# Kernel tuning notes

Measured on AMD Instinct MI355X. Metric: run time of the kernel, lower is better.

Reference implementation:

```python
"""Hybrid chunk-causal streaming encoder: one inference step for two request groups that share weights.

Layer pattern (DEPTH = 4): even layers run mixers A (chunked gMLP spatial gating, 8 heads) and
B (multi-scale trailing pooling, 4 channel groups) as parallel head groups behind one combined
input projection and one output projection. Odd layers run C (Conformer convolution module) and
D (short gated width-3 convolution) the same way. Every layer is followed by a squared-ReLU MLP.
Pre-RMSNorm before each sub-layer, plain residual adds, final RMSNorm.

Inputs:
  x_prompt      (BATCH, SEQ, D_MODEL)          first SEQ frames of BATCH new streams (positions 0..SEQ-1)
  x_sample      (DEC_BATCH, DEC_SEQ, D_MODEL)  next frames of running streams (positions PAST_LEN..)
  state_pool    (N_EVEN, DEC_BATCH, 15, B_WIDTH)  last 15 pooling-input rows per even layer
  state_conv_c  (N_ODD, DEC_BATCH, 30, C_WIDTH)   last 30 GLU-output rows (width-31 conv) per odd layer
  state_conv_d  (N_ODD, DEC_BATCH, 2, D_WIDTH)    last 2 gated rows (width-3 conv) per odd layer
  followed by all weights.

Output tuple:
  y_prompt        (BATCH, SEQ, D_MODEL)
  y_sample        (DEC_BATCH, DEC_SEQ, D_MODEL)
  new_pool_p      (N_EVEN, BATCH, 15, B_WIDTH)
  new_conv_c_p    (N_ODD, BATCH, 30, C_WIDTH)
  new_conv_d_p    (N_ODD, BATCH, 2, D_WIDTH)
  new_a_v_s       (N_EVEN, DEC_BATCH, DEC_SEQ, A_WIDTH)  normalised v rows of the new 128-block
  new_pool_s      (N_EVEN, DEC_BATCH, 15, B_WIDTH)
  new_conv_c_s    (N_ODD, DEC_BATCH, 30, C_WIDTH)
  new_conv_d_s    (N_ODD, DEC_BATCH, 2, D_WIDTH)
"""
import jax, jax.numpy as jnp
from jax import lax

D_MODEL = 1024
BATCH = 2
SEQ = 8192
DEPTH = 4
DEC_BATCH = 32
DEC_SEQ = 64
PAST_LEN = 4096

CHUNK = 64
N_EVEN = DEPTH - DEPTH // 2
N_ODD = DEPTH // 2
A_HEADS = 8
A_HEAD_DIM = D_MODEL // 16
A_WIDTH = A_HEADS * A_HEAD_DIM
A_BLOCK = 128
POOL_WINDOWS = (2, 4, 8, 16)
B_GROUPS = len(POOL_WINDOWS)
B_GROUP_DIM = D_MODEL // 8
B_WIDTH = B_GROUPS * B_GROUP_DIM
POOL_HIST = max(POOL_WINDOWS) - 1
C_WIDTH = D_MODEL // 2
C_KERNEL = 31
D_WIDTH = D_MODEL // 2
D_KERNEL = 3
EVEN_IN = 2 * A_WIDTH + B_WIDTH
ODD_IN = 2 * C_WIDTH + 3 * D_WIDTH
MIX_WIDTH = A_WIDTH + B_WIDTH
D_FF = 4 * D_MODEL
EPS = 1e-6


def rms_norm(x, g):
    xf = x.astype(jnp.float32)
    y = xf * lax.rsqrt(jnp.mean(xf * xf, axis=-1, keepdims=True) + EPS)
    return (y * g.astype(jnp.float32)).astype(x.dtype)


def layer_norm(x, g, b):
    xf = x.astype(jnp.float32)
    mu = jnp.mean(xf, axis=-1, keepdims=True)
    xc = xf - mu
    y = xc * lax.rsqrt(jnp.mean(xc * xc, axis=-1, keepdims=True) + EPS)
    return (y * g.astype(jnp.float32) + b.astype(jnp.float32)).astype(x.dtype)


def causal_dwconv(x_ext, w):
    c = w.shape[1]
    return lax.conv_general_dilated(
        x_ext, w[:, None, :].astype(x_ext.dtype), window_strides=(1,), padding="VALID",
        dimension_numbers=("NWC", "WIO", "NWC"), feature_group_count=c)


def chunk_gating(u, v, w_s, b_s):
    n, t = v.shape[0], v.shape[1]
    nb = -(-t // A_BLOCK)
    pad = nb * A_BLOCK - t
    vp = jnp.pad(v, ((0, 0), (0, pad), (0, 0), (0, 0))).reshape(n, nb, A_BLOCK, A_HEADS, A_HEAD_DIM)
    cidx = jnp.arange(A_BLOCK) // CHUNK
    mask = (cidx[None, :] <= cidx[:, None]).astype(w_s.dtype)
    mixed = jnp.einsum("hij,nbjhc->nbihc", w_s * mask[None], vp)
    mixed = mixed + b_s.T[None, None, :, :, None]
    mixed = mixed.reshape(n, nb * A_BLOCK, A_HEADS, A_HEAD_DIM)[:, :t]
    return u * mixed


def multiscale_pool(xb_ext, pos0):
    n, te, _ = xb_ext.shape
    t = te - POOL_HIST
    xf = xb_ext.astype(jnp.float32)
    csum = jnp.concatenate([jnp.zeros((n, 1, B_WIDTH), jnp.float32), jnp.cumsum(xf, axis=1)], axis=1)
    pos = pos0 + jnp.arange(t)
    outs = []
    for g, w in enumerate(POOL_WINDOWS):
        cg = csum[..., g * B_GROUP_DIM:(g + 1) * B_GROUP_DIM]
        end = cg[:, POOL_HIST + 1:POOL_HIST + 1 + t]
        start = cg[:, POOL_HIST + 1 - w:POOL_HIST + 1 - w + t]
        cnt = jnp.minimum(w, pos + 1).astype(jnp.float32)[None, :, None]
        outs.append((end - start) / cnt)
    return jnp.concatenate(outs, axis=-1) - xf[:, POOL_HIST:]


def even_mixer(h, pos0, hist_pool, w_in, w_out, a_w_s, a_b_s, a_ln_g, a_ln_b, b_pool_w, b_scale):
    n, t, _ = h.shape
    z = h @ w_in
    a = jax.nn.gelu(z[..., :2 * A_WIDTH])
    u = a[..., :A_WIDTH]
    v = layer_norm(a[..., A_WIDTH:], a_ln_g, a_ln_b)
    ya = chunk_gating(u.reshape(n, t, A_HEADS, A_HEAD_DIM), v.reshape(n, t, A_HEADS, A_HEAD_DIM),
                      a_w_s, a_b_s).reshape(n, t, A_WIDTH)
    xb_ext = jnp.concatenate([hist_pool.astype(z.dtype), z[..., 2 * A_WIDTH:]], axis=1)
    pooled = multiscale_pool(xb_ext, pos0).astype(h.dtype).reshape(n, t, B_GROUPS, B_GROUP_DIM)
    yb = jnp.einsum("ntgc,gcd->ntgd", pooled, b_pool_w).reshape(n, t, B_WIDTH) * b_scale
    y = jnp.concatenate([ya, yb], axis=-1) @ w_out
    return y, v, xb_ext[:, -POOL_HIST:]


def odd_mixer(h, hist_c, hist_d, w_in, w_out, c_conv_w, c_conv_b, c_ln_g, c_ln_b, d_conv_w):
    z = h @ w_in
    c_in = z[..., :C_WIDTH] * jax.nn.sigmoid(z[..., C_WIDTH:2 * C_WIDTH])
    c_ext = jnp.concatenate([hist_c.astype(z.dtype), c_in], axis=1)
    c = causal_dwconv(c_ext, c_conv_w) + c_conv_b
    c = jax.nn.silu(layer_norm(c, c_ln_g, c_ln_b))
    o = 2 * C_WIDTH
    gate_b = z[..., o:o + D_WIDTH]
    gate_c = z[..., o + D_WIDTH:o + 2 * D_WIDTH]
    xt = z[..., o + 2 * D_WIDTH:]
    d_ext = jnp.concatenate([hist_d.astype(z.dtype), gate_c * xt], axis=1)
    d = gate_b * causal_dwconv(d_ext, d_conv_w)
    y = jnp.concatenate([c, d], axis=-1) @ w_out
    return y, c_ext[:, -(C_KERNEL - 1):], d_ext[:, -(D_KERNEL - 1):]


def trunk(x, pos0, hist_pool, hist_c, hist_d, norm_mix_g, norm_ffn_g, final_norm_g,
          w_in_even, w_out_even, a_w_s, a_b_s, a_ln_g, a_ln_b, b_pool_w, b_scale,
          w_in_odd, w_out_odd, c_conv_w, c_conv_b, c_ln_g, c_ln_b, d_conv_w, w_ff1, w_ff2):
    vs, pools, cs, ds = [], [], [], []
    for layer in range(DEPTH):
        i = layer // 2
        h = rms_norm(x, norm_mix_g[layer])
        if layer % 2 == 0:
            y, v_rows, pool_rows = even_mixer(h, pos0, hist_pool[i], w_in_even[i], w_out_even[i],
                                              a_w_s[i], a_b_s[i], a_ln_g[i], a_ln_b[i],
                                              b_pool_w[i], b_scale[i])
            vs.append(v_rows)
            pools.append(pool_rows)
        else:
            y, c_rows, d_rows = odd_mixer(h, hist_c[i], hist_d[i], w_in_odd[i], w_out_odd[i],
                                          c_conv_w[i], c_conv_b[i], c_ln_g[i], c_ln_b[i], d_conv_w[i])
            cs.append(c_rows)
            ds.append(d_rows)
        x = x + y
        h = rms_norm(x, norm_ffn_g[layer])
        x = x + jnp.square(jax.nn.relu(h @ w_ff1[layer])) @ w_ff2[layer]
    return rms_norm(x, final_norm_g), jnp.stack(vs), jnp.stack(pools), jnp.stack(cs), jnp.stack(ds)


def setup_inputs(seed: int = 0) -> dict:
    key = jax.random.key(seed)
    ks = jax.random.split(key, 32)
    f32 = jnp.float32

    def nrm(k, shape, scale):
        return jax.random.normal(k, shape, f32) * scale

    return {
        "x_prompt": nrm(ks[0], (BATCH, SEQ, D_MODEL), 1.0),
        "x_sample": nrm(ks[1], (DEC_BATCH, DEC_SEQ, D_MODEL), 1.0),
        "state_pool": nrm(ks[2], (N_EVEN, DEC_BATCH, POOL_HIST, B_WIDTH), 1.0),
        "state_conv_c": nrm(ks[3], (N_ODD, DEC_BATCH, C_KERNEL - 1, C_WIDTH), 0.5),
        "state_conv_d": nrm(ks[4], (N_ODD, DEC_BATCH, D_KERNEL - 1, D_WIDTH), 1.0),
        "norm_mix_g": 1.0 + nrm(ks[5], (DEPTH, D_MODEL), 0.05),
        "norm_ffn_g": 1.0 + nrm(ks[6], (DEPTH, D_MODEL), 0.05),
        "final_norm_g": 1.0 + nrm(ks[7], (D_MODEL,), 0.05),
        "w_in_even": nrm(ks[8], (N_EVEN, D_MODEL, EVEN_IN), D_MODEL ** -0.5),
        "w_out_even": nrm(ks[9], (N_EVEN, MIX_WIDTH, D_MODEL), 0.5 * MIX_WIDTH ** -0.5),
        "a_w_s": nrm(ks[10], (N_EVEN, A_HEADS, A_BLOCK, A_BLOCK), A_BLOCK ** -0.5),
        "a_b_s": 1.0 + nrm(ks[11], (N_EVEN, A_HEADS, A_BLOCK), 0.05),
        "a_ln_g": 1.0 + nrm(ks[12], (N_EVEN, A_WIDTH), 0.05),
        "a_ln_b": nrm(ks[13], (N_EVEN, A_WIDTH), 0.02),
        "b_pool_w": nrm(ks[14], (N_EVEN, B_GROUPS, B_GROUP_DIM, B_GROUP_DIM), B_GROUP_DIM ** -0.5),
        "b_scale": 1.0 + nrm(ks[15], (N_EVEN, B_WIDTH), 0.1),
        "w_in_odd": nrm(ks[16], (N_ODD, D_MODEL, ODD_IN), D_MODEL ** -0.5),
        "w_out_odd": nrm(ks[17], (N_ODD, MIX_WIDTH, D_MODEL), 0.5 * MIX_WIDTH ** -0.5),
        "c_conv_w": nrm(ks[18], (N_ODD, C_KERNEL, C_WIDTH), C_KERNEL ** -0.5),
        "c_conv_b": nrm(ks[19], (N_ODD, C_WIDTH), 0.02),
        "c_ln_g": 1.0 + nrm(ks[20], (N_ODD, C_WIDTH), 0.05),
        "c_ln_b": nrm(ks[21], (N_ODD, C_WIDTH), 0.02),
        "d_conv_w": nrm(ks[22], (N_ODD, D_KERNEL, D_WIDTH), D_KERNEL ** -0.5),
        "w_ff1": nrm(ks[23], (DEPTH, D_MODEL, D_FF), D_MODEL ** -0.5),
        "w_ff2": nrm(ks[24], (DEPTH, D_FF, D_MODEL), 0.5 * D_FF ** -0.5),
    }


def reference(x_prompt, x_sample, state_pool, state_conv_c, state_conv_d,
              norm_mix_g, norm_ffn_g, final_norm_g,
              w_in_even, w_out_even, a_w_s, a_b_s, a_ln_g, a_ln_b, b_pool_w, b_scale,
              w_in_odd, w_out_odd, c_conv_w, c_conv_b, c_ln_g, c_ln_b, d_conv_w, w_ff1, w_ff2):
    nb = x_prompt.shape[0]
    dt = x_prompt.dtype
    zero_pool = jnp.zeros((N_EVEN, nb, POOL_HIST, B_WIDTH), dt)
    zero_c = jnp.zeros((N_ODD, nb, C_KERNEL - 1, C_WIDTH), dt)
    zero_d = jnp.zeros((N_ODD, nb, D_KERNEL - 1, D_WIDTH), dt)
    y_prompt, _, new_pool_p, new_conv_c_p, new_conv_d_p = trunk(
        x_prompt, 0, zero_pool, zero_c, zero_d, norm_mix_g, norm_ffn_g, final_norm_g,
        w_in_even, w_out_even, a_w_s, a_b_s, a_ln_g, a_ln_b, b_pool_w, b_scale,
        w_in_odd, w_out_odd, c_conv_w, c_conv_b, c_ln_g, c_ln_b, d_conv_w, w_ff1, w_ff2)
    y_sample, new_a_v_s, new_pool_s, new_conv_c_s, new_conv_d_s = trunk(
        x_sample, PAST_LEN, state_pool, state_conv_c, state_conv_d, norm_mix_g, norm_ffn_g, final_norm_g,
        w_in_even, w_out_even, a_w_s, a_b_s, a_ln_g, a_ln_b, b_pool_w, b_scale,
        w_in_odd, w_out_odd, c_conv_w, c_conv_b, c_ln_g, c_ln_b, d_conv_w, w_ff1, w_ff2)
    return (y_prompt, y_sample, new_pool_p, new_conv_c_p, new_conv_d_p,
            new_a_v_s, new_pool_s, new_conv_c_s, new_conv_d_s)
```

## Files before the change

### kernel.hip

```cpp
#include <hip/hip_runtime.h>
#include <hip/hip_cooperative_groups.h>
#include <cstdio>
#include <cstdint>
#ifndef PROBE_SYNC2
#define PROBE_SYNC2 0
#define PROBE_MIX2 0
#define PROBE_CVT2 0
#define PROBE_FF1X2 0
#define PROBE_IN2 0
#define PROBE_OUT2 0
#define PROBE_FF2X2 0
#endif
namespace pg8 {
#define PG8_LAS __attribute__((address_space(3)))
typedef unsigned short bf16_t;
typedef short bf16x8 __attribute__((ext_vector_type(8)));
typedef float f32x4 __attribute__((ext_vector_type(4)));
typedef unsigned u32x4 __attribute__((ext_vector_type(4)));
constexpr int BM = 256, BK = 64, HALF = 128, HTB = HALF * BK * 2  , STAGE_BYTES = 8 * HTB, NXCD = 8, WGM = 8;

__host__ __device__ __forceinline__ int lds_byte(int r, int c) { const int st = (r >> 4) * 2 + (c >> 5), rr = r & 15, cc = c & 31, ob = rr * 64 + cc * 2; return st * 1024 + (ob ^ (((ob >> 9) & 1) << 5)); }
__host__ __device__ __forceinline__ void stage_rc(int b, int& R, int& C) { const int st = b / 1024, sb = b % 1024, swz = sb ^ (((sb >> 9) & 1) << 5); R = (st >> 1) * 16 + swz / 64; C = (st & 1) * 32 + (swz % 64) / 2; }
__host__ __device__ __forceinline__ int perm32(int rho) { const int n = rho >> 4, i = rho & 15; return 8 * (i >> 2) + 4 * n + (i & 3); }

struct Unit { int pm, pn, kt0, nkt, split; };
struct Gemm { const bf16_t* A; const bf16_t* Bt; int M, N, K; };

template <int NN> struct StaticOrderT {
    static constexpr int nM = 72, nN = NN, nwg = nM * nN, nkt_unused = 0;
    int G, c, nkt;
    __host__ __device__ void init(int K, int G_, int c_) { G = G_; c = c_; nkt = K / BK; }
    __host__ __device__ static void tile_of(int L, Unit& u) {
        static_assert(nwg % NXCD == 0 && nM % WGM == 0, "order constants");
        const int q = nwg / NXCD, xcd = L % NXCD, off = L / NXCD, wgid = xcd * q + off;
        const int nig = WGM * nN, gid = wgid / nig, fm = gid * WGM;
        u.pm = fm + ((wgid % nig) % WGM); u.pn = (wgid % nig) / WGM; }
    __host__ __device__ bool next(int i, Unit& u) const {
        const int L = i * G + c; if (L >= nwg) return false;
        tile_of(L, u); u.kt0 = 0; u.nkt = nkt; u.split = -1; return true;
    }
    __device__ __forceinline__ void a_ready(const Unit&) const {}
    __device__ __forceinline__ void done(const Unit&) const {}
};
constexpr int NS = 4;
struct TailOrder256 : StaticOrderT<4> {
    __host__ __device__ bool next(int i, Unit& u) const {
        const bool has_tail = c < 32 * NS, tail_now = has_tail && i == 0, full_now = has_tail ? (i == 1) : (i == 0);
        if (!(tail_now || full_now)) return false;
        tile_of(tail_now ? 256 + c / NS : c, u);
        u.nkt = tail_now ? nkt / NS : nkt; u.split = tail_now ? c % NS : -1; u.kt0 = tail_now ? (c % NS) * (nkt / NS) : 0;
        return true;
    }
};
__device__ __forceinline__ unsigned cvt_pk_bf16(float lo, float hi) { unsigned r; asm volatile("v_cvt_pk_bf16_f32 %0, %1, %2" : "=v"(r) : "v"(lo), "v"(hi)); return r; }
typedef float f32x2 __attribute__((ext_vector_type(2)));
constexpr float NORM_EPS = 1e-6f;
constexpr size_t EPI_WS_XB = (size_t)26 << 20, EPI_WS_SS = (size_t)206 << 20, EPI_WS_PART = (size_t)218 << 20, EPI_WS_CNT = (size_t)250 << 20;
typedef float f32x2e __attribute__((ext_vector_type(2)));
__device__ __forceinline__ float gelu_tanh(float v) {
    const float z = v * (1.0f + 0.044715f * v * v) * (-1.5957691216f * 1.4426950409f);
    return v * __builtin_amdgcn_rcpf(1.0f + __builtin_amdgcn_exp2f(z));
}
__device__ __forceinline__ float sigm(float g) { return __builtin_amdgcn_rcpf(1.0f + __builtin_amdgcn_exp2f(g * -1.4426950409f)); }
__device__ __forceinline__ float row_rstd(const float* ss, int row, int fq) {
    const f32x4 sp = *(const f32x4*)(ss + (size_t)row * 16 + fq * 4); float sr = (sp[0] + sp[1]) + (sp[2] + sp[3]); sr += __shfl_xor(sr, 16); sr += __shfl_xor(sr, 32);
    return __builtin_amdgcn_rsqf(sr * (1.0f / 1024.0f) + NORM_EPS);
}
__device__ __forceinline__ void row_rstd8(const float* ss, int row0, int fq, float (&rs)[2][4]) {
    f32x4 sp[2][4];
#pragma unroll
    for (int ai = 0; ai < 2; ++ai)
#pragma unroll
        for (int m = 0; m < 4; ++m) sp[ai][m] = *(const f32x4*)(ss + (size_t)(row0 + ai * HALF + m * 16) * 16 + fq * 4);
    asm volatile("" ::: "memory");
#pragma unroll
    for (int ai = 0; ai < 2; ++ai)
#pragma unroll
        for (int m = 0; m < 4; ++m) { float sr = (sp[ai][m][0] + sp[ai][m][1]) + (sp[ai][m][2] + sp[ai][m][3]); sr += __shfl_xor(sr, 16); sr += __shfl_xor(sr, 32);
            rs[ai][m] = __builtin_amdgcn_rsqf(sr * (1.0f / 1024.0f) + NORM_EPS); }
}
template <int MODE> struct EpiAct {
    static constexpr bool PERM = true, AFTER_DRAIN = false;
    bf16_t* O; int ldc; const float* ss; float* vst;
    __device__ __forceinline__ void operator()(f32x4 (&acc)[2][2][4][2], const Unit& u, int wr, int wc, int fr_, int fq_, int wid, int lane_) const {
        int fr = fr_, fq = fq_, lane = lane_; asm volatile("" : "+v"(fr), "+v"(fq), "+v"(lane));
        const int row0 = u.pm * BM + wr * 64 + fr, col0 = u.pn * BM + wc * 32 + 8 * fq;
        const bool act = (MODE == 0) && (u.pn < 4); const bool st = (MODE == 0) && (u.pn == 2 || u.pn == 3);
        float rsv[2][4]; row_rstd8(ss, row0, fq, rsv);
#pragma unroll
        for (int ai = 0; ai < 2; ++ai)
#pragma unroll
            for (int m = 0; m < 4; ++m) { const int row = row0 + ai * HALF + m * 16; const float rs = rsv[ai][m];
                bf16_t* rowp = O + (size_t)row * ldc + col0; float s1 = 0.f, s2 = 0.f;
#pragma unroll
                for (int bj = 0; bj < 2; ++bj) { f32x4 v0 = acc[ai][bj][m][0] * rs, v1 = acc[ai][bj][m][1] * rs;
                    if (MODE == 0) { if (act) {
#pragma unroll
                        for (int e = 0; e < 4; ++e) { v0[e] = gelu_tanh(v0[e]); v1[e] = gelu_tanh(v1[e]); } }
                        if (st) { s1 += (v0[0] + v0[1]) + (v0[2] + v0[3]) + (v1[0] + v1[1]) + (v1[2] + v1[3]);
                                  s2 += (v0[0] * v0[0] + v0[1] * v0[1]) + (v0[2] * v0[2] + v0[3] * v0[3]) + (v1[0] * v1[0] + v1[1] * v1[1]) + (v1[2] * v1[2] + v1[3] * v1[3]); } }
                    if (MODE == 2) {
#pragma unroll
                        for (int e = 0; e < 4; ++e) { const float a = fmaxf(v0[e], 0.f), b = fmaxf(v1[e], 0.f); v0[e] = a * a; v1[e] = b * b; } }
                    u32x4 w; w.x = cvt_pk_bf16(v0[0], v0[1]); w.y = cvt_pk_bf16(v0[2], v0[3]); w.z = cvt_pk_bf16(v1[0], v1[1]); w.w = cvt_pk_bf16(v1[2], v1[3]);
                    *(u32x4*)(rowp + bj * HALF) = w; }
                if (MODE == 0) { if (st) { s1 += __shfl_xor(s1, 16); s1 += __shfl_xor(s1, 32); s2 += __shfl_xor(s2, 16); s2 += __shfl_xor(s2, 32);
                    if (fq == 0) *(f32x2e*)(vst + (size_t)row * 16 + ((u.pn - 2) * 4 + wc) * 2) = (f32x2e){s1, s2}; } } }
    }
};
struct EpiOdd {
    static constexpr bool PERM = true, AFTER_DRAIN = false;
    bf16_t* O; const float* ss;
    __device__ __forceinline__ void operator()(f32x4 (&acc)[2][2][4][2], const Unit& u, int wr, int wc, int fr_, int fq_, int wid, int lane_) const {
        int fr = fr_, fq = fq_, lane = lane_; asm volatile("" : "+v"(fr), "+v"(fq), "+v"(lane));
        const int row0 = u.pm * BM + wr * 64 + fr, cin = wc * 32 + 8 * fq;
        const int mode = u.pn < 4 ? 0 : (u.pn < 8 ? 1 : 2);
        const int cbase = mode == 0 ? 128 * u.pn : (mode == 1 ? 1024 + 128 * (u.pn - 4) : 512 + 256 * (u.pn - 8));
        float rsv[2][4]; row_rstd8(ss, row0, fq, rsv);
#pragma unroll
        for (int ai = 0; ai < 2; ++ai)
#pragma unroll
            for (int m = 0; m < 4; ++m) { const int row = row0 + ai * HALF + m * 16; const float rs = rsv[ai][m];
                bf16_t* rowp = O + (size_t)row * 1536 + cbase + cin;
                f32x4 a0 = acc[ai][0][m][0] * rs, a1 = acc[ai][0][m][1] * rs, b0 = acc[ai][1][m][0] * rs, b1 = acc[ai][1][m][1] * rs;
                if (mode == 2) {
                    u32x4 w; w.x = cvt_pk_bf16(a0[0], a0[1]); w.y = cvt_pk_bf16(a0[2], a0[3]); w.z = cvt_pk_bf16(a1[0], a1[1]); w.w = cvt_pk_bf16(a1[2], a1[3]); *(u32x4*)rowp = w;
                    u32x4 x; x.x = cvt_pk_bf16(b0[0], b0[1]); x.y = cvt_pk_bf16(b0[2], b0[3]); x.z = cvt_pk_bf16(b1[0], b1[1]); x.w = cvt_pk_bf16(b1[2], b1[3]); *(u32x4*)(rowp + HALF) = x;
                } else {
                    if (mode == 0) {
#pragma unroll
                        for (int e = 0; e < 4; ++e) { b0[e] = sigm(b0[e]); b1[e] = sigm(b1[e]); } }
                    a0 = a0 * b0; a1 = a1 * b1;
                    u32x4 w; w.x = cvt_pk_bf16(a0[0], a0[1]); w.y = cvt_pk_bf16(a0[2], a0[3]); w.z = cvt_pk_bf16(a1[0], a1[1]); w.w = cvt_pk_bf16(a1[2], a1[3]); *(u32x4*)rowp = w;
                } }
    }
};
struct EpiRes {
    static constexpr bool PERM = true, AFTER_DRAIN = false;
    float* X; unsigned char* wsb; int use;
#if PROBE_OUT2 || PROBE_FF2X2
    int dry;
#endif
    __device__ __forceinline__ void operator()(f32x4 (&acc)[2][2][4][2], const Unit& u, int wr, int wc, int fr_, int fq_, int wid, int lane_) const {
        int fr = fr_, fq = fq_, lane = lane_; asm volatile("" : "+v"(fr), "+v"(fq), "+v"(lane));
#if PROBE_OUT2 || PROBE_FF2X2
        if (dry) return;
#endif
        if (u.split >= 0) {
            typedef unsigned long long u64;
            const int s = u.split, tt = (int)blockIdx.x / NS; float* part = (float*)(wsb + EPI_WS_PART); unsigned* cnt = (unsigned*)(wsb + EPI_WS_CNT) + use * 256 + tt * 8 + wid;
            u64* P = (u64*)(part + (((size_t)tt * NS + s) * 8 + wid) * 8192) + lane * 2;
#pragma unroll
            for (int q = 0; q < 4; ++q) if (q != s) {
#pragma unroll
                for (int mm = 0; mm < 2; ++mm)
#pragma unroll
                    for (int bj = 0; bj < 2; ++bj)
#pragma unroll
                        for (int n = 0; n < 2; ++n) { const f32x4 v = acc[q >> 1][bj][2 * (q & 1) + mm][n]; u64* p = P + (q * 8 + (mm * 2 + bj) * 2 + n) * 128;
                            __hip_atomic_store(p, ((u64)__float_as_uint(v[1]) << 32) | __float_as_uint(v[0]), __ATOMIC_RELAXED, __HIP_MEMORY_SCOPE_AGENT);
                            __hip_atomic_store(p + 1, ((u64)__float_as_uint(v[3]) << 32) | __float_as_uint(v[2]), __ATOMIC_RELAXED, __HIP_MEMORY_SCOPE_AGENT); } }
            asm volatile("s_waitcnt vmcnt(0)" ::: "memory");
            if (lane == 0) (void)__hip_atomic_fetch_add(cnt, 1u, __ATOMIC_RELAXED, __HIP_MEMORY_SCOPE_AGENT);
            { unsigned spins = 0;
              while ((unsigned)__builtin_amdgcn_readfirstlane((int)__hip_atomic_load(cnt, __ATOMIC_RELAXED, __HIP_MEMORY_SCOPE_AGENT)) < (unsigned)NS) { __builtin_amdgcn_s_sleep(2); if (++spins > (1u << 22)) break; } }
#pragma unroll
            for (int q = 0; q < 4; ++q) if (q == s) {
#pragma unroll
                for (int mm = 0; mm < 2; ++mm)
#pragma unroll
                    for (int bj = 0; bj < 2; ++bj)
#pragma unroll
                        for (int n = 0; n < 2; ++n) { const int ro = (q * 8 + (mm * 2 + bj) * 2 + n) * 128; f32x4 sum = (f32x4){0.f, 0.f, 0.f, 0.f};
#pragma unroll
                            for (int sp = 0; sp < NS; ++sp) {
                                if (sp == s) sum += acc[q >> 1][bj][2 * (q & 1) + mm][n];
                                else { const u64* qp = (const u64*)(part + (((size_t)tt * NS + sp) * 8 + wid) * 8192) + lane * 2 + ro;
                                    const u64 lo = __hip_atomic_load(qp, __ATOMIC_RELAXED, __HIP_MEMORY_SCOPE_AGENT), hi = __hip_atomic_load(qp + 1, __ATOMIC_RELAXED, __HIP_MEMORY_SCOPE_AGENT);
                                    sum += (f32x4){__uint_as_float((unsigned)lo), __uint_as_float((unsigned)(lo >> 32)), __uint_as_float((unsigned)hi), __uint_as_float((unsigned)(hi >> 32))}; } }
                            acc[q >> 1][bj][2 * (q & 1) + mm][n] = sum; } }
        }
        const int row0 = u.pm * BM + wr * 64 + fr, col0 = u.pn * BM + wc * 32 + 8 * fq;
        bf16_t* XB = (bf16_t*)(wsb + EPI_WS_XB); float* ssout = (float*)(wsb + EPI_WS_SS) + (size_t)(use + 1) * (18432 * 16);
        const float* xsrc = X - (u.pm < 64 ? 0 : (size_t)16384 * 1024) * 0;
        if (use == 0) { typedef const float* const __attribute__((address_space(4)))* KP; const KP ka = (KP)__builtin_amdgcn_kernarg_segment_ptr(); xsrc = (u.pm < 64) ? ka[0] : ka[1] - (size_t)16384 * 1024; }
#pragma unroll
        for (int ai = 0; ai < 2; ++ai)
#pragma unroll
            for (int m = 0; m < 4; ++m) { if (u.split >= 0 && (ai * 2 + (m >> 1)) != u.split) continue;
                const int row = row0 + ai * HALF + m * 16; float sq = 0.f;
                float* xp = X + (size_t)row * 1024 + col0; bf16_t* bp = XB + (size_t)row * 1024 + col0;
                const float* sp_ = xsrc + (size_t)row * 1024 + col0;
#pragma unroll
                for (int bj = 0; bj < 2; ++bj) { const f32x4 x0 = *(const f32x4*)(sp_ + bj * HALF) + acc[ai][bj][m][0], x1 = *(const f32x4*)(sp_ + bj * HALF + 4) + acc[ai][bj][m][1];
                    *(f32x4*)(xp + bj * HALF) = x0; *(f32x4*)(xp + bj * HALF + 4) = x1;
                    sq += (x0[0] * x0[0] + x0[1] * x0[1]) + (x0[2] * x0[2] + x0[3] * x0[3]) + (x1[0] * x1[0] + x1[1] * x1[1]) + (x1[2] * x1[2] + x1[3] * x1[3]);
                    u32x4 w; w.x = cvt_pk_bf16(x0[0], x0[1]); w.y = cvt_pk_bf16(x0[2], x0[3]); w.z = cvt_pk_bf16(x1[0], x1[1]); w.w = cvt_pk_bf16(x1[2], x1[3]);
                    if (use != 7) *(u32x4*)(bp + bj * HALF) = w; }
                sq += __shfl_xor(sq, 16); sq += __shfl_xor(sq, 32);
                if (fq == 0) ssout[(size_t)row * 16 + u.pn * 4 + wc] = sq;
                if (m == 3) asm volatile("" ::: "memory"); }
    }
};

template <class Epi, class Sched, bool ALIGN_EPI = false, bool SP2 = false>
__device__ __forceinline__ void gemm_phase(PG8_LAS unsigned char* lds, const Gemm g, const Sched& S, const Epi& E, const int tid_in) {
    const int tid = tid_in, wid = __builtin_amdgcn_readfirstlane(tid >> 6), lane = tid & 63, wr = wid >> 2, wc = wid & 3, fr = lane & 15, fq = lane >> 4;
    const int K = g.K;
    unsigned voffA[2], voffB[2];
#pragma unroll
    for (int i = 0; i < 2; ++i) { int R, C; stage_rc(tid * 16 + i * 8192, R, C); const int Rb = Epi::PERM ? ((R & ~31) + perm32(R & 31)) : R;
        voffA[i] = (unsigned)(R * K + C) * 2u; voffB[i] = (unsigned)(Rb * K + C) * 2u; }
    const size_t kstep = (size_t)(BK * 2);
    const size_t hstep = (size_t)HALF * K * 2;
    const size_t tstep = 2 * hstep;
    const unsigned ldsw = (unsigned)wid * 1024u;
    const int aoff = lds_byte(wr * 64 + fr, fq * 8), boff = lds_byte(wc * 32 + fr, fq * 8);
#define PG8_SA(b, h) (((b) * 2 + (h)) * HTB)
#define PG8_SB(b, h) ((4 + (b) * 2 + (h)) * HTB)
#define PG8_STAGE(bufoff, gbase, voff) do { _Pragma("unroll") for (int _i = 0; _i < 2; ++_i) \
        __builtin_amdgcn_global_load_lds((const unsigned*)((const char*)(gbase) + (voff)[_i]), (PG8_LAS unsigned*)(lds + (bufoff) + ldsw + _i * 8192), 16, 0, 0); } while (0)
#define PG8_LDA(dst, b, h) do { _Pragma("unroll") for (int m = 0; m < 4; ++m) _Pragma("unroll") for (int k = 0; k < 2; ++k) dst[m][k] = *(const PG8_LAS bf16x8*)(lds + PG8_SA(b, h) + aoff + m * 2048 + k * 1024); } while (0)
#define PG8_LDB(dst, b, h) do { _Pragma("unroll") for (int n = 0; n < 2; ++n) _Pragma("unroll") for (int k = 0; k < 2; ++k) dst[n][k] = *(const PG8_LAS bf16x8*)(lds + PG8_SB(b, h) + boff + n * 2048 + k * 1024); } while (0)
#define PG8_MMA(ai, bj, At, Bt) do { __builtin_amdgcn_s_setprio(1); _Pragma("unroll") for (int m = 0; m < 4; ++m) _Pragma("unroll") for (int n = 0; n < 2; ++n) _Pragma("unroll") for (int k = 0; k < 2; ++k) \
        acc[ai][bj][m][n] = __builtin_amdgcn_mfma_f32_16x16x32_bf16(Bt[n][k], At[m][k], acc[ai][bj][m][n], 0, 0, 0); __builtin_amdgcn_s_setprio(0); } while (0)
#define PG8_WAIT_V(n) asm volatile("s_waitcnt vmcnt(" #n ")" ::: "memory")
#define PG8_WAIT_L(n) asm volatile("s_waitcnt lgkmcnt(" #n ")" ::: "memory")
#define PG8_BAR __builtin_amdgcn_s_barrier()
#define PG8_SCHED __builtin_amdgcn_sched_barrier(0)
    Unit cur, nxt; int ui = 0;
    if (!S.next(0, cur)) return;
    f32x4 acc[2][2][4][2];
#pragma unroll
    for (int a = 0; a < 2; ++a)
#pragma unroll
        for (int b = 0; b < 2; ++b)
#pragma unroll
            for (int m = 0; m < 4; ++m)
#pragma unroll
                for (int n = 0; n < 2; ++n) acc[a][b][m][n] = (f32x4){0.f, 0.f, 0.f, 0.f};
    bf16x8 At[4][2], B0[2][2], B1[2][2];
    const char* cA = (const char*)g.A + (size_t)cur.pm * tstep + (size_t)cur.kt0 * kstep; const char* cB = (const char*)g.Bt + (size_t)cur.pn * tstep + (size_t)cur.kt0 * kstep;
    S.a_ready(cur);
    if constexpr (SP2) {
        PG8_STAGE(PG8_SB(0, 0), cB, voffB); PG8_STAGE(PG8_SB(0, 1), cB + hstep, voffB); PG8_STAGE(PG8_SA(0, 0), cA, voffA); PG8_STAGE(PG8_SA(0, 1), cA + hstep, voffA);
        if (wr == 1) PG8_BAR;
        PG8_WAIT_V(2); PG8_BAR;
        PG8_STAGE(PG8_SB(1, 0), cB + kstep, voffB); PG8_STAGE(PG8_SA(1, 0), cA + kstep, voffA); PG8_STAGE(PG8_SB(1, 1), cB + hstep + kstep, voffB);
        PG8_WAIT_V(6); PG8_BAR;
    } else {
        PG8_STAGE(PG8_SB(0, 0), cB, voffB); PG8_STAGE(PG8_SA(0, 0), cA, voffA); PG8_STAGE(PG8_SB(0, 1), cB + hstep, voffB); PG8_STAGE(PG8_SA(0, 1), cA + hstep, voffA);
        if (wr == 1) PG8_BAR;
        PG8_WAIT_V(4); PG8_BAR;
        PG8_STAGE(PG8_SB(1, 0), cB + kstep, voffB); PG8_STAGE(PG8_SA(1, 0), cA + kstep, voffA); PG8_STAGE(PG8_SB(1, 1), cB + hstep + kstep, voffB);
        PG8_WAIT_V(6); PG8_BAR;
    }
    for (;;) {
        const bool has_next = S.next(ui + 1, nxt);
        const char* nA = has_next ? (const char*)g.A + (size_t)nxt.pm * tstep + (size_t)nxt.kt0 * kstep : cA; const char* nB = has_next ? (const char*)g.Bt + (size_t)nxt.pn * tstep + (size_t)nxt.kt0 * kstep : cB;
        const int nt = cur.nkt;
        for (int t = 0; t < nt; t += 2) {
            const bool last = (t == nt - 2);
            const char* a1 = cA + (size_t)(t + 1) * kstep;
            const char* a2 = last ? nA : cA + (size_t)(t + 2) * kstep; const char* b2 = last ? nB : cB + (size_t)(t + 2) * kstep;
            const char* a3 = a2 + kstep; const char* b3 = b2 + kstep;
            if (last && has_next) S.a_ready(nxt);
            if constexpr (SP2) {
            PG8_LDB(B0, 0, 0); PG8_LDB(B1, 0, 1); PG8_SCHED; PG8_LDA(At, 0, 0); PG8_STAGE(PG8_SA(1, 1), a1 + hstep, voffA);
            PG8_WAIT_V(8); PG8_WAIT_L(0); PG8_BAR; PG8_MMA(0, 0, At, B0); PG8_MMA(0, 1, At, B1); PG8_BAR; PG8_SCHED;
            PG8_LDA(At, 0, 1); PG8_STAGE(PG8_SB(0, 0), b2, voffB); PG8_STAGE(PG8_SB(0, 1), b2 + hstep, voffB); PG8_STAGE(PG8_SA(0, 0), a2, voffA);
            PG8_WAIT_V(8); PG8_WAIT_L(0); PG8_BAR; PG8_MMA(1, 0, At, B0); PG8_MMA(1, 1, At, B1); PG8_BAR; PG8_SCHED;
            PG8_LDB(B0, 1, 0); PG8_LDB(B1, 1, 1); PG8_SCHED; PG8_LDA(At, 1, 0); PG8_STAGE(PG8_SA(0, 1), a2 + hstep, voffA);
            PG8_WAIT_V(8); PG8_WAIT_L(0); PG8_BAR; PG8_MMA(0, 0, At, B0); PG8_MMA(0, 1, At, B1); PG8_BAR; PG8_SCHED;
            PG8_LDA(At, 1, 1); PG8_STAGE(PG8_SB(1, 0), b3, voffB); PG8_STAGE(PG8_SB(1, 1), b3 + hstep, voffB); PG8_STAGE(PG8_SA(1, 0), a3, voffA);
            PG8_WAIT_V(8); PG8_WAIT_L(0); PG8_BAR; PG8_MMA(1, 0, At, B0); PG8_MMA(1, 1, At, B1); PG8_BAR; PG8_SCHED;
            } else {
            PG8_LDB(B0, 0, 0); PG8_SCHED; PG8_LDA(At, 0, 0); PG8_STAGE(PG8_SA(1, 1), a1 + hstep, voffA);
            PG8_WAIT_L(8); PG8_BAR; PG8_WAIT_L(0); PG8_MMA(0, 0, At, B0); PG8_BAR; PG8_SCHED;
            PG8_LDB(B1, 0, 1); PG8_STAGE(PG8_SB(0, 0), b2, voffB);
            PG8_BAR; PG8_WAIT_L(0); PG8_MMA(0, 1, At, B1); PG8_BAR;
            PG8_LDA(At, 0, 1); PG8_STAGE(PG8_SA(0, 0), a2, voffA);
            PG8_BAR; PG8_WAIT_L(0); PG8_MMA(1, 0, At, B0); PG8_BAR; PG8_SCHED;
            PG8_STAGE(PG8_SB(0, 1), b2 + hstep, voffB);
            PG8_WAIT_V(6); PG8_BAR; PG8_MMA(1, 1, At, B1); PG8_BAR;
            PG8_LDB(B0, 1, 0); PG8_SCHED; PG8_LDA(At, 1, 0); PG8_STAGE(PG8_SA(0, 1), a2 + hstep, voffA);
            PG8_WAIT_L(8); PG8_BAR; PG8_WAIT_L(0); PG8_MMA(0, 0, At, B0); PG8_BAR; PG8_SCHED;
            PG8_LDB(B1, 1, 1); PG8_STAGE(PG8_SB(1, 0), b3, voffB);
            PG8_BAR; PG8_WAIT_L(0); PG8_MMA(0, 1, At, B1); PG8_BAR;
            PG8_LDA(At, 1, 1); PG8_STAGE(PG8_SA(1, 0), a3, voffA);
            PG8_BAR; PG8_WAIT_L(0); PG8_MMA(1, 0, At, B0); PG8_BAR; PG8_SCHED;
            PG8_STAGE(PG8_SB(1, 1), b3 + hstep, voffB);
            PG8_WAIT_V(6); PG8_BAR; PG8_MMA(1, 1, At, B1); PG8_BAR;
            }
        }
        if constexpr (ALIGN_EPI) { if (wr == 0) PG8_BAR; }
        if constexpr (!Epi::AFTER_DRAIN) { E(acc, cur, wr, wc, fr, fq, wid, lane); S.done(cur); }
        if (!has_next) break;
#pragma unroll
        for (int a = 0; a < 2; ++a)
#pragma unroll
            for (int b = 0; b < 2; ++b)
#pragma unroll
                for (int m = 0; m < 4; ++m)
#pragma unroll
                    for (int n = 0; n < 2; ++n) acc[a][b][m][n] = (f32x4){0.f, 0.f, 0.f, 0.f};
        cur = nxt; cA = nA; cB = nB; ++ui;
        if constexpr (ALIGN_EPI) { if (wr == 1) PG8_BAR; }
    }
    PG8_WAIT_V(0);
    if constexpr (!ALIGN_EPI) { if (wr == 0) PG8_BAR; }
    PG8_BAR;
    if constexpr (Epi::AFTER_DRAIN) { E.fused(acc, cur, wr, wc, fr, fq, lds, wid, lane); S.done(cur); }
#undef PG8_SA
#undef PG8_SB
#undef PG8_STAGE
#undef PG8_LDA
#undef PG8_LDB
#undef PG8_MMA
#undef PG8_WAIT_V
#undef PG8_WAIT_L
#undef PG8_BAR
#undef PG8_SCHED
}
}

namespace cg = cooperative_groups;
#define GAS __attribute__((address_space(1)))
#define LAS __attribute__((address_space(3)))
typedef unsigned short bf16;
typedef unsigned v4u __attribute__((ext_vector_type(4)));
typedef unsigned v2u __attribute__((ext_vector_type(2)));
typedef float f32x4 __attribute__((ext_vector_type(4)));
typedef float f32x2 __attribute__((ext_vector_type(2)));
typedef short bf16x8 __attribute__((ext_vector_type(8)));

constexpr int NWAVES = 8, NTHR = 512;
constexpr int D = 1024, MP = 16384, MS = 2048, M = MP + MS, FF = 4096, EVEN_IN = 1536, ODD_IN = 2560, SEQ = 8192;
constexpr float EPS = 1e-6f;
constexpr int LDS_BYTES = 147456;
constexpr size_t MiB = 1u << 20;
constexpr size_t WS_SS = 206 * MiB;
constexpr size_t WS_WIN = 1 * MiB;
constexpr size_t WS_WOUT = 6 * MiB;
constexpr size_t WS_WFF1 = 10 * MiB;
constexpr size_t WS_WFF2 = 18 * MiB;
constexpr size_t WS_XB = 26 * MiB;
constexpr size_t WS_H = 62 * MiB;
constexpr size_t WS_Z = WS_H;
constexpr size_t WS_MIX = 152 * MiB;
constexpr size_t WS_PART = 218 * MiB;
constexpr size_t WS_CNT = 250 * MiB;
constexpr size_t CNT_BYTES = 8 * 256 * 4;
constexpr size_t WS_BAR = WS_CNT + CNT_BYTES;
constexpr size_t ZERO_BYTES = 24576;
constexpr size_t WS_VST = 251 * MiB;
constexpr size_t WS_END = 253 * MiB;
// ... 311 lines not shown
                a = a * rstd * g0 + b0; b = b * rstd * g1 + b1;
#pragma unroll
                for (int e = 0; e < 4; ++e) { a[e] = a[e] * sigmoidf_(a[e]); b[e] = b[e] * sigmoidf_(b[e]); }
                *(v4u*)(MIX + (size_t)(row0 + 16 * sb + lr) * D + lane * 8) = pack8(a, b);
            }
            __syncthreads();
        }
    }
}

#define RLX_AGENT __ATOMIC_RELAXED, __HIP_MEMORY_SCOPE_AGENT
#define XB_TMO      128
#define XB_XCNT(j)  (256  + 64 * (j))
#define XB_XSUB(j)  (1280 + 64 * (j))
#define XB_XGEN(j)  (2304 + 64 * (j))
#define XB_TOP      3328
#define XB_TOPGEN   3392
#define XCD_BAR_WORDS 3456
#define XB_SPIN_CAP (1u << 18)

__device__ __forceinline__ unsigned xb_ld(unsigned* p)              { return __hip_atomic_load(p, __ATOMIC_RELAXED, __HIP_MEMORY_SCOPE_AGENT); }
__device__ __forceinline__ unsigned xb_add(unsigned* p, unsigned v) { return __hip_atomic_fetch_add(p, v, __ATOMIC_RELAXED, __HIP_MEMORY_SCOPE_AGENT); }
__device__ __forceinline__ unsigned xb_xcc_id() { return (unsigned)__builtin_amdgcn_s_getreg((3 << 11) | 20) & 0xFu; }
#define XB_SPIN(cond, bar) do { unsigned _sp = 0; while (cond) { __builtin_amdgcn_s_sleep(1); \
    if ((++_sp & 255u) == 0u) { if (xb_ld(&(bar)[XB_TMO])) break; if (_sp > XB_SPIN_CAP) { atomicAdd(&(bar)[XB_TMO], 1u); break; } } } } while (0)

struct XcdBarrier {
    unsigned* bar; unsigned x;
    volatile LAS unsigned* st;
};

__device__ __forceinline__ XcdBarrier xcd_barrier_post(unsigned* bar, volatile LAS unsigned* st) {
    XcdBarrier b; b.bar = bar; b.x = xb_xcc_id(); b.st = st;
    if (threadIdx.x == 0) (void)xb_add(&bar[XB_XCNT(b.x)], 1u);
    return b;
}
__device__ __forceinline__ void xcd_barrier_complete(unsigned* bar, unsigned x, unsigned& nloc, unsigned& nx) {
    const unsigned G = gridDim.x * gridDim.y * gridDim.z;
    unsigned sum, cnt, mine, sp = 0u;
    for (;;) {
        sum = 0u; cnt = 0u; mine = 0u;
#pragma unroll
        for (unsigned j = 0; j < 16; ++j) { const unsigned c = xb_ld(&bar[XB_XCNT(j)]); sum += c; cnt += (c > 0u) ? 1u : 0u; mine = (j == x) ? c : mine; }
        if (sum == G) break;
        __builtin_amdgcn_s_sleep(1);
        if ((++sp & 255u) == 0u) { if (xb_ld(&bar[XB_TMO])) break; if (sp > XB_SPIN_CAP) { atomicAdd(&bar[XB_TMO], 1u); break; } }
    }
    nloc = mine > 0u ? mine : 1u; nx = cnt > 0u ? cnt : 1u;
}

__device__ __forceinline__ void xcd_barrier(const XcdBarrier& b) {
    asm volatile("s_waitcnt vmcnt(0)" ::: "memory");
    __syncthreads();
    if (threadIdx.x == 0) {
        unsigned* bar = b.bar;
        __builtin_amdgcn_s_waitcnt(0);
        unsigned nloc = b.st[0], nx = b.st[1];
        if (nloc == 0u) { xcd_barrier_complete(bar, b.x, nloc, nx); b.st[0] = nloc; b.st[1] = nx; }
        const unsigned old = xb_add(&bar[XB_XSUB(b.x)], 1u);
        const unsigned gen = old / nloc;
        if (old + 1u == (gen + 1u) * nloc) {
            __builtin_amdgcn_fence(__ATOMIC_RELEASE, "agent");
            asm volatile("s_waitcnt vmcnt(0)" ::: "memory");
            const unsigned og = xb_add(&bar[XB_TOP], 1u);
            const unsigned tg = og / nx;
            if (og + 1u == (tg + 1u) * nx) xb_add(&bar[XB_TOPGEN], 1u);
            else XB_SPIN(xb_ld(&bar[XB_TOPGEN]) == tg, bar);
            __builtin_amdgcn_fence(__ATOMIC_ACQUIRE, "agent");
            xb_add(&bar[XB_XGEN(b.x)], 1u);
            asm volatile("s_waitcnt vmcnt(0)" ::: "memory");
        } else {
            XB_SPIN(xb_ld(&bar[XB_XGEN(b.x)]) == gen, bar);
            __builtin_amdgcn_fence(__ATOMIC_ACQUIRE, "agent");
            asm volatile("s_waitcnt vmcnt(0)" ::: "memory");
        }
    }
    __syncthreads();
}

__global__ void __launch_bounds__(NTHR, 2) fwd_megakernel(Args A_unused) {
    extern __shared__ __attribute__((aligned(16))) unsigned char lds_raw[];
    LAS unsigned char* lds = (LAS unsigned char*)lds_raw;
    cg::grid_group grid = cg::this_grid();
    const CArgs A0 = (CArgs)__builtin_amdgcn_kernarg_segment_ptr();
    const int G = gridDim.x, bx = blockIdx.x;
    volatile LAS unsigned* xst = (volatile LAS unsigned*)(lds + LDS_BYTES - 64);
    if (threadIdx.x < 2) xst[threadIdx.x] = 0u;
    __syncthreads();
    const XcdBarrier xbar = xcd_barrier_post((unsigned*)(A0->ws + WS_BAR), xst);
#define GRID_SYNC1() xcd_barrier(xbar)
#define GRID_SYNC_CG() do { asm volatile("s_waitcnt vmcnt(0) lgkmcnt(0)" ::: "memory"); grid.sync(); } while (0)
#if PROBE_SYNC2
#define GRID_SYNC() do { GRID_SYNC1(); GRID_SYNC1(); } while (0)
#else
#define GRID_SYNC() GRID_SYNC1()
#endif
#define GRID_SYNC_UNUSED() do { } while (0)
#define PHASE_BEGIN() CArgs A = A0; LAUNDER_S(A); int tid = threadIdx.x; LAUNDER_V(tid); const int lane = tid & 63, wave = __builtin_amdgcn_readfirstlane(tid >> 6); const int gw = bx * NWAVES + wave, NGW = G * NWAVES; \
    unsigned char* ws = A->ws; float* X = A->out + O_Y; float* SS = (float*)(ws + WS_SS); bf16* XB = (bf16*)(ws + WS_XB); (void)lane; (void)gw; (void)NGW; (void)X; (void)SS; (void)XB

    {
        PHASE_BEGIN();
        cvt_run(A, 2, 0, 0, 1, 0, 0, 0, 0, 0, lds, gw, NGW, wave, lane);
        for (int m0 = gw; m0 < M; m0 += 3 * NGW) {
            f32x4 v[3][4];
#pragma unroll
            for (int r = 0; r < 3; ++r) { const int m = m0 + r * NGW; if (m < M) { const float* src = (m < MP) ? (A->in[0] + (size_t)m * D) : (A->in[1] + (size_t)(m - MP) * D);
#pragma unroll
                for (int j = 0; j < 4; ++j) v[r][j] = *(const f32x4*)(src + (lane + 64 * j) * 4); } }
#pragma unroll
            for (int r = 0; r < 3; ++r) { const int m = m0 + r * NGW; if (m < M) { float s2 = 0.f;
#pragma unroll
                for (int j = 0; j < 4; ++j) { s2 += (v[r][j][0] * v[r][j][0] + v[r][j][1] * v[r][j][1]) + (v[r][j][2] * v[r][j][2] + v[r][j][3] * v[r][j][3]);
                    v2u o; o.x = pk2(v[r][j][0], v[r][j][1]); o.y = pk2(v[r][j][2], v[r][j][3]); *(v2u*)(XB + (size_t)m * D + (lane + 64 * j) * 4) = o; }
                s2 = wave_sum(s2);
                if (lane < 4) *(f32x4*)(SS + (size_t)m * 16 + lane * 4) = (f32x4){lane == 0 ? s2 : 0.f, 0.f, 0.f, 0.f}; } }
        }
    }
    GRID_SYNC_CG();

#pragma unroll 1
    for (int layer = 0; layer < 4; ++layer) {
        const int i2 = layer >> 1; const bool odd = layer & 1;
#pragma unroll 1
        for (int rep = 0; rep < 1 + PROBE_IN2; ++rep) {
        if (!odd) { PHASE_BEGIN(); pg8::Gemm g{XB, (const bf16*)(ws + WS_WIN), M, EVEN_IN, D}; pg8::StaticOrderT<6> S; S.init(D, G, bx);
            pg8::EpiAct<0> E{(bf16*)(ws + WS_Z), EVEN_IN, SS + (size_t)(2 * layer) * M * 16, (float*)(ws + WS_VST)};
            pg8::gemm_phase<pg8::EpiAct<0>, pg8::StaticOrderT<6>, true, true>(lds, g, S, E, tid); }
        else { PHASE_BEGIN(); pg8::Gemm g{XB, (const bf16*)(ws + WS_WIN), M, ODD_IN, D}; pg8::StaticOrderT<10> S; S.init(D, G, bx);
            pg8::EpiOdd E{(bf16*)(ws + WS_Z), SS + (size_t)(2 * layer) * M * 16};
            pg8::gemm_phase<pg8::EpiOdd, pg8::StaticOrderT<10>, true, true>(lds, g, S, E, tid); } }
        GRID_SYNC();
#pragma unroll 1
        for (int rep = 0; rep < 1 + PROBE_MIX2; ++rep) {
        if (!odd) { PHASE_BEGIN(); for (int q = bx; q < M / 64; q += G) even_unit(A, i2, q, lds, tid, wave, lane); }
        else { PHASE_BEGIN(); for (int q = bx; q < M / 64; q += G) odd_unit(A, i2, q, lds, tid, wave, lane); }
        __syncthreads(); }
#pragma unroll 1
        for (int rep = 0; rep < 1 + PROBE_CVT2; ++rep)
        { PHASE_BEGIN();
          const bool skew = (G == 256); const int cgw = skew ? gw - 32 * NWAVES : gw, cng = skew ? NGW - 32 * NWAVES : NGW;
          if (cgw >= 0 && layer == 0) cvt_run(A, 1, 2, 0, 0, 0, 0, 0, 0, 0, lds, cgw, cng, wave, lane); }
        GRID_SYNC();
#pragma unroll 1
        for (int rep = 0; rep < 1 + PROBE_OUT2; ++rep)
        { PHASE_BEGIN(); pg8::Gemm g{(const bf16*)(ws + WS_MIX), (const bf16*)(ws + WS_WOUT + (size_t)(layer & 1) * 2 * MiB), M, D, D}; pg8::EpiRes E{X, ws, 2 * layer};
#if PROBE_OUT2 || PROBE_FF2X2
          E.dry = rep < PROBE_OUT2;
#endif

          if (G == 256) { pg8::TailOrder256 S; S.init(D, G, bx); pg8::gemm_phase<pg8::EpiRes, pg8::TailOrder256, true, true>(lds, g, S, E, tid); }
          else { pg8::StaticOrderT<4> S; S.init(D, G, bx); pg8::gemm_phase<pg8::EpiRes, pg8::StaticOrderT<4>, true, true>(lds, g, S, E, tid); } }
        { PHASE_BEGIN();
          const bool skew = (G == 256); const int cgw = skew ? gw - 128 * NWAVES : gw, cng = skew ? NGW - 128 * NWAVES : NGW;
          if (cgw >= 0) { if (layer < 3) cvt_run(A, 2, 3, layer, 0, layer + 1, 0, 0, 0, 0, lds, cgw, cng, wave, lane); else cvt_run(A, 1, 3, layer, 0, 0, 0, 0, 0, 0, lds, cgw, cng, wave, lane); } }
        GRID_SYNC();
#pragma unroll 1
        for (int rep = 0; rep < 1 + PROBE_FF1X2; ++rep)
        { PHASE_BEGIN(); pg8::Gemm g{XB, (const bf16*)(ws + WS_WFF1), M, FF, D}; pg8::StaticOrderT<16> S; S.init(D, G, bx);
          pg8::EpiAct<2> E{(bf16*)(ws + WS_H), FF, SS + (size_t)(2 * layer + 1) * M * 16, nullptr};
          pg8::gemm_phase<pg8::EpiAct<2>, pg8::StaticOrderT<16>, true, true>(lds, g, S, E, tid); }
        GRID_SYNC();
#pragma unroll 1
        for (int rep = 0; rep < 1 + PROBE_FF2X2; ++rep)
        { PHASE_BEGIN(); pg8::Gemm g{(const bf16*)(ws + WS_H), (const bf16*)(ws + WS_WFF2), M, D, FF}; pg8::EpiRes E{X, ws, 2 * layer + 1};
#if PROBE_OUT2 || PROBE_FF2X2
          E.dry = rep < PROBE_FF2X2;
#endif

          if (G == 256) { pg8::TailOrder256 S; S.init(FF, G, bx); pg8::gemm_phase<pg8::EpiRes, pg8::TailOrder256, true, true>(lds, g, S, E, tid); }
          else { pg8::StaticOrderT<4> S; S.init(FF, G, bx); pg8::gemm_phase<pg8::EpiRes, pg8::StaticOrderT<4>, true, true>(lds, g, S, E, tid); } }
        if (layer < 3) { PHASE_BEGIN();
          const bool skew = (G == 256); const int cgw = skew ? gw - 128 * NWAVES : gw, cng = skew ? NGW - 128 * NWAVES : NGW;
          if (cgw >= 0) cvt_run(A, 2, 1, layer + 1, 2, layer + 1, 0, 0, 0, 0, lds, cgw, cng, wave, lane); }
        GRID_SYNC();
    }
    {
        PHASE_BEGIN();
        const float* fg = A->in[7]; const float* ss = SS + (size_t)8 * M * 16;
        f32x4 gv[4];
#pragma unroll
        for (int j = 0; j < 4; ++j) gv[j] = *(const f32x4*)(fg + (lane + 64 * j) * 4);
        for (int m0 = gw; m0 < M; m0 += 3 * NGW) {
            f32x4 v[3][4]; float sp[3];
#pragma unroll
            for (int r = 0; r < 3; ++r) { const int m = m0 + r * NGW; if (m < M) { sp[r] = lane < 16 ? ss[(size_t)m * 16 + lane] : 0.f;
#pragma unroll
                for (int j = 0; j < 4; ++j) v[r][j] = *(const f32x4*)(X + (size_t)m * D + (lane + 64 * j) * 4); } }
#pragma unroll
            for (int r = 0; r < 3; ++r) { const int m = m0 + r * NGW; if (m < M) { const float rs = __builtin_amdgcn_rsqf(wave_sum(sp[r]) * (1.0f / 1024.0f) + EPS);
#pragma unroll
                for (int j = 0; j < 4; ++j) *(f32x4*)(X + (size_t)m * D + (lane + 64 * j) * 4) = v[r][j] * rs * gv[j]; } }
        }
    }
}

extern "C" void kernel_launch(void* const* d_in, const int* in_sizes, int n_in, void* d_out, int out_size, void* d_ws, size_t ws_size, hipStream_t stream) {
    static int grid = 0;
    if (grid == 0) {
        if (n_in != 25 || (size_t)out_size != O_END || ws_size < WS_END) { fprintf(stderr, "kernel_launch: unexpected shapes (n_in %d out %d ws %zu)\n", n_in, out_size, ws_size); grid = -1; return; }
        int dev = 0, cus = 0, per_cu = 0;
        (void)hipGetDevice(&dev); (void)hipDeviceGetAttribute(&cus, hipDeviceAttributeMultiprocessorCount, dev);
        (void)hipFuncSetAttribute((const void*)fwd_megakernel, hipFuncAttributeMaxDynamicSharedMemorySize, LDS_BYTES);
        (void)hipOccupancyMaxActiveBlocksPerMultiprocessor(&per_cu, (const void*)fwd_megakernel, NTHR, LDS_BYTES);
        (void)hipGetLastError();
        if (per_cu < 1) per_cu = 1;
        grid = cus * per_cu;
        fprintf(stderr, "kernel_launch: cus %d per_cu %d grid %d ws %zu\n", cus, per_cu, grid, ws_size);
    }
    if (grid < 0) return;
    (void)hipMemsetAsync((unsigned char*)d_ws + WS_CNT, 0, ZERO_BYTES, stream);
    Args a{};
    for (int i = 0; i < 25; ++i) a.in[i] = (const float*)d_in[i];
    a.out = (float*)d_out; a.ws = (unsigned char*)d_ws;
    void* args[] = {&a};
    hipError_t e = hipLaunchCooperativeKernel((const void*)fwd_megakernel, dim3(grid), dim3(NTHR), args, LDS_BYTES, stream);
    if (e != hipSuccess) fprintf(stderr, "cooperative launch failed: %s (grid %d)\n", hipGetErrorString(e), grid);
}
```

Measured before the change: 2.386 ms.

## Defer split-K partial reduction to dedicated tail waves instead of in-epilogue spin

Split-K tiles in the residual epilogue used to publish their partials, spin until all splits arrived, and then each reduce one quarter of the tile. Now every split publishes all of its partials and returns at once. Waves in blocks 128 and up then run a separate tail_job that waits on the counter, sums the partials and applies the residual add, bf16 convert and sum-of-squares. This removes the busy-wait stall from the GEMM waves, at the cost of extra partial-buffer traffic because the own-slice partial is now written too, and a dependency on the tail-tile mapping (StaticOrderT<4>::tile_of(256+tt)) matching the split units produced by TailOrder256.

```diff
diff --git a/kernel.hip b/kernel.hip
--- a/kernel.hip
+++ b/kernel.hip
@@ -151,7 +151,7 @@
             const int s = u.split, tt = (int)blockIdx.x / NS; float* part = (float*)(wsb + EPI_WS_PART); unsigned* cnt = (unsigned*)(wsb + EPI_WS_CNT) + use * 256 + tt * 8 + wid;
             u64* P = (u64*)(part + (((size_t)tt * NS + s) * 8 + wid) * 8192) + lane * 2;
 #pragma unroll
-            for (int q = 0; q < 4; ++q) if (q != s) {
+            for (int q = 0; q < 4; ++q)
 #pragma unroll
                 for (int mm = 0; mm < 2; ++mm)
 #pragma unroll
@@ -159,26 +159,10 @@
 #pragma unroll
                         for (int n = 0; n < 2; ++n) { const f32x4 v = acc[q >> 1][bj][2 * (q & 1) + mm][n]; u64* p = P + (q * 8 + (mm * 2 + bj) * 2 + n) * 128;
                             __hip_atomic_store(p, ((u64)__float_as_uint(v[1]) << 32) | __float_as_uint(v[0]), __ATOMIC_RELAXED, __HIP_MEMORY_SCOPE_AGENT);
-                            __hip_atomic_store(p + 1, ((u64)__float_as_uint(v[3]) << 32) | __float_as_uint(v[2]), __ATOMIC_RELAXED, __HIP_MEMORY_SCOPE_AGENT); } }
+                            __hip_atomic_store(p + 1, ((u64)__float_as_uint(v[3]) << 32) | __float_as_uint(v[2]), __ATOMIC_RELAXED, __HIP_MEMORY_SCOPE_AGENT); }
             asm volatile("s_waitcnt vmcnt(0)" ::: "memory");
             if (lane == 0) (void)__hip_atomic_fetch_add(cnt, 1u, __ATOMIC_RELAXED, __HIP_MEMORY_SCOPE_AGENT);
-            { unsigned spins = 0;
-              while ((unsigned)__builtin_amdgcn_readfirstlane((int)__hip_atomic_load(cnt, __ATOMIC_RELAXED, __HIP_MEMORY_SCOPE_AGENT)) < (unsigned)NS) { __builtin_amdgcn_s_sleep(2); if (++spins > (1u << 22)) break; } }
-#pragma unroll
-            for (int q = 0; q < 4; ++q) if (q == s) {
-#pragma unroll
-                for (int mm = 0; mm < 2; ++mm)
-#pragma unroll
-                    for (int bj = 0; bj < 2; ++bj)
-#pragma unroll
-                        for (int n = 0; n < 2; ++n) { const int ro = (q * 8 + (mm * 2 + bj) * 2 + n) * 128; f32x4 sum = (f32x4){0.f, 0.f, 0.f, 0.f};
-#pragma unroll
-                            for (int sp = 0; sp < NS; ++sp) {
-                                if (sp == s) sum += acc[q >> 1][bj][2 * (q & 1) + mm][n];
-                                else { const u64* qp = (const u64*)(part + (((size_t)tt * NS + sp) * 8 + wid) * 8192) + lane * 2 + ro;
-                                    const u64 lo = __hip_atomic_load(qp, __ATOMIC_RELAXED, __HIP_MEMORY_SCOPE_AGENT), hi = __hip_atomic_load(qp + 1, __ATOMIC_RELAXED, __HIP_MEMORY_SCOPE_AGENT);
-                                    sum += (f32x4){__uint_as_float((unsigned)lo), __uint_as_float((unsigned)(lo >> 32)), __uint_as_float((unsigned)hi), __uint_as_float((unsigned)(hi >> 32))}; } }
-                            acc[q >> 1][bj][2 * (q & 1) + mm][n] = sum; } }
+            return;
         }
         const int row0 = u.pm * BM + wr * 64 + fr, col0 = u.pn * BM + wc * 32 + 8 * fq;
         bf16_t* XB = (bf16_t*)(wsb + EPI_WS_XB); float* ssout = (float*)(wsb + EPI_WS_SS) + (size_t)(use + 1) * (18432 * 16);
@@ -187,8 +171,7 @@
 #pragma unroll
         for (int ai = 0; ai < 2; ++ai)
 #pragma unroll
-            for (int m = 0; m < 4; ++m) { if (u.split >= 0 && (ai * 2 + (m >> 1)) != u.split) continue;
-                const int row = row0 + ai * HALF + m * 16; float sq = 0.f;
+            for (int m = 0; m < 4; ++m) { const int row = row0 + ai * HALF + m * 16; float sq = 0.f;
                 float* xp = X + (size_t)row * 1024 + col0; bf16_t* bp = XB + (size_t)row * 1024 + col0;
                 const float* sp_ = xsrc + (size_t)row * 1024 + col0;
 #pragma unroll
@@ -202,6 +185,41 @@
                 if (m == 3) asm volatile("" ::: "memory"); }
     }
 };
+__device__ __forceinline__ void tail_job(float* X, unsigned char* wsb, int use, int job, int lane) {
+    typedef unsigned long long u64;
+    const int tt = job >> 5, w = (job >> 2) & 7, s = job & 3, wr = w >> 2, wc = w & 3, fr = lane & 15, fq = lane >> 4;
+    float* part = (float*)(wsb + EPI_WS_PART); unsigned* cnt = (unsigned*)(wsb + EPI_WS_CNT) + use * 256 + tt * 8 + w;
+    { unsigned spins = 0;
+      while ((unsigned)__builtin_amdgcn_readfirstlane((int)__hip_atomic_load(cnt, __ATOMIC_RELAXED, __HIP_MEMORY_SCOPE_AGENT)) < (unsigned)NS) { __builtin_amdgcn_s_sleep(2); if (++spins > (1u << 22)) break; } }
+    f32x4 v[2][2][2];
+#pragma unroll
+    for (int mm = 0; mm < 2; ++mm)
+#pragma unroll
+        for (int bj = 0; bj < 2; ++bj)
+#pragma unroll
+            for (int n = 0; n < 2; ++n) { f32x4 sum = (f32x4){0.f, 0.f, 0.f, 0.f};
+#pragma unroll
+                for (int sp = 0; sp < NS; ++sp) { const u64* qp = (const u64*)(part + (((size_t)tt * NS + sp) * 8 + w) * 8192) + lane * 2 + (s * 8 + (mm * 2 + bj) * 2 + n) * 128;
+                    const u64 lo = __hip_atomic_load(qp, __ATOMIC_RELAXED, __HIP_MEMORY_SCOPE_AGENT), hi = __hip_atomic_load(qp + 1, __ATOMIC_RELAXED, __HIP_MEMORY_SCOPE_AGENT);
+                    sum += (f32x4){__uint_as_float((unsigned)lo), __uint_as_float((unsigned)(lo >> 32)), __uint_as_float((unsigned)hi), __uint_as_float((unsigned)(hi >> 32))}; }
+                v[mm][bj][n] = sum; }
+    Unit u; StaticOrderT<4>::tile_of(256 + tt, u);
+    const int ai = s >> 1, row0 = u.pm * BM + ai * HALF + wr * 64 + fr, col0 = u.pn * BM + wc * 32 + 8 * fq;
+    bf16_t* XB = (bf16_t*)(wsb + EPI_WS_XB); float* ssout = (float*)(wsb + EPI_WS_SS) + (size_t)(use + 1) * (18432 * 16);
+    const float* xsrc = X;
+    if (use == 0) { typedef const float* const __attribute__((address_space(4)))* KP; const KP ka = (KP)__builtin_amdgcn_kernarg_segment_ptr(); xsrc = (u.pm < 64) ? ka[0] : ka[1] - (size_t)16384 * 1024; }
+#pragma unroll
+    for (int mm = 0; mm < 2; ++mm) { const int row = row0 + (2 * (s & 1) + mm) * 16; float sq = 0.f;
+        float* xp = X + (size_t)row * 1024 + col0; bf16_t* bp = XB + (size_t)row * 1024 + col0; const float* sp_ = xsrc + (size_t)row * 1024 + col0;
+#pragma unroll
+        for (int bj = 0; bj < 2; ++bj) { const f32x4 x0 = *(const f32x4*)(sp_ + bj * HALF) + v[mm][bj][0], x1 = *(const f32x4*)(sp_ + bj * HALF + 4) + v[mm][bj][1];
+            *(f32x4*)(xp + bj * HALF) = x0; *(f32x4*)(xp + bj * HALF + 4) = x1;
+            sq += (x0[0] * x0[0] + x0[1] * x0[1]) + (x0[2] * x0[2] + x0[3] * x0[3]) + (x1[0] * x1[0] + x1[1] * x1[1]) + (x1[2] * x1[2] + x1[3] * x1[3]);
+            u32x4 wv; wv.x = cvt_pk_bf16(x0[0], x0[1]); wv.y = cvt_pk_bf16(x0[2], x0[3]); wv.z = cvt_pk_bf16(x1[0], x1[1]); wv.w = cvt_pk_bf16(x1[2], x1[3]);
+            if (use != 7) *(u32x4*)(bp + bj * HALF) = wv; }
+        sq += __shfl_xor(sq, 16); sq += __shfl_xor(sq, 32);
+        if (fq == 0) ssout[(size_t)row * 16 + u.pn * 4 + wc] = sq; }
+}
 
 template <class Epi, class Sched, bool ALIGN_EPI = false, bool SP2 = false>
 __device__ __forceinline__ void gemm_phase(PG8_LAS unsigned char* lds, const Gemm g, const Sched& S, const Epi& E, const int tid_in) {
@@ -819,6 +837,7 @@
           if (G == 256) { pg8::TailOrder256 S; S.init(D, G, bx); pg8::gemm_phase<pg8::EpiRes, pg8::TailOrder256, true, true>(lds, g, S, E, tid); }
           else { pg8::StaticOrderT<4> S; S.init(D, G, bx); pg8::gemm_phase<pg8::EpiRes, pg8::StaticOrderT<4>, true, true>(lds, g, S, E, tid); } }
         { PHASE_BEGIN();
+          if (G == 256 && bx >= 128) pg8::tail_job(X, ws, 2 * layer, (bx - 128) * NWAVES + wave, lane);
           const bool skew = (G == 256); const int cgw = skew ? gw - 128 * NWAVES : gw, cng = skew ? NGW - 128 * NWAVES : NGW;
           if (cgw >= 0) { if (layer < 3) cvt_run(A, 2, 3, layer, 0, layer + 1, 0, 0, 0, 0, lds, cgw, cng, wave, lane); else cvt_run(A, 1, 3, layer, 0, 0, 0, 0, 0, 0, lds, cgw, cng, wave, lane); } }
         GRID_SYNC();
@@ -837,6 +856,7 @@
 
           if (G == 256) { pg8::TailOrder256 S; S.init(FF, G, bx); pg8::gemm_phase<pg8::EpiRes, pg8::TailOrder256, true, true>(lds, g, S, E, tid); }
           else { pg8::StaticOrderT<4> S; S.init(FF, G, bx); pg8::gemm_phase<pg8::EpiRes, pg8::StaticOrderT<4>, true, true>(lds, g, S, E, tid); } }
+        { PHASE_BEGIN(); if (G == 256 && bx >= 128) pg8::tail_job(X, ws, 2 * layer + 1, (bx - 128) * NWAVES + wave, lane); }
         if (layer < 3) { PHASE_BEGIN();
           const bool skew = (G == 256); const int cgw = skew ? gw - 128 * NWAVES : gw, cng = skew ? NGW - 128 * NWAVES : NGW;
           if (cgw >= 0) cvt_run(A, 2, 1, layer + 1, 2, layer + 1, 0, 0, 0, 0, lds, cgw, cng, wave, lane); }
```

After: 2.325 ms. 1.03x faster.
